# Optimization experiments

Hardware: AMD Instinct MI355X
Metric: run time of the kernel (lower is better)

Reference implementation:

```python
"""Hybrid bidirectional encoder block with parallel head groups (Hymba-style).

Each layer: RMSNorm -> one combined input projection whose columns are split
between two parallel mixer groups that read the same normalised input:
  * group A (512 ch, 8 channel groups): Conformer convolution module
    (GLU -> centred depthwise conv width 31 -> LayerNorm -> swish -> pointwise)
  * group B (8 heads x 64): 2-D neighbourhood attention on a (ROWS, 64) token
    grid, window min(8, ROWS) x 16 clamped at borders, per-head 2-D relative
    position bias.
Each group output gets a per-head RMSNorm and is multiplied by its own SiLU
gate path (Mamba-style widening), the groups are concatenated and sent through
one output projection, then added to the residual. A final RMSNorm follows.

Inputs: x (BATCH, SEQ, D_MODEL) float32 plus per-layer parameters stacked on a
leading DEPTH axis. Output: (BATCH, SEQ, D_MODEL).
"""
import jax, jax.numpy as jnp
from jax import lax

D_MODEL = 1024
BATCH = 2
SEQ = 8192
DEPTH = 1

D_MIX = D_MODEL
CONV_CH = D_MIX // 2
CONV_GROUPS = 8
N_HEADS = 8
HEAD_DIM = 64
ATT_CH = N_HEADS * HEAD_DIM
CONV_WIDTH = 31
GRID_W = 64
MAX_KH = 8
KW = 16
EPS = 1e-6
PROJ_OUT = 3 * CONV_CH + 4 * ATT_CH


def rms_norm(x, g):
    x32 = x.astype(jnp.float32)
    y = x32 * lax.rsqrt(jnp.mean(x32 * x32, axis=-1, keepdims=True) + EPS)
    return (y * g.astype(jnp.float32)).astype(x.dtype)


def layer_norm(x, g, b):
    x32 = x.astype(jnp.float32)
    mu = jnp.mean(x32, axis=-1, keepdims=True)
    var = jnp.mean(jnp.square(x32 - mu), axis=-1, keepdims=True)
    y = (x32 - mu) * lax.rsqrt(var + EPS)
    return (y * g.astype(jnp.float32) + b.astype(jnp.float32)).astype(x.dtype)


def grouped_rms_norm(y, g, n_groups):
    B, T, C = y.shape
    y32 = y.astype(jnp.float32).reshape(B, T, n_groups, C // n_groups)
    y32 = y32 * lax.rsqrt(jnp.mean(y32 * y32, axis=-1, keepdims=True) + EPS)
    return (y32.reshape(B, T, C) * g.astype(jnp.float32)).astype(y.dtype)


def conformer_conv(glu_a, glu_b, dw_w, dw_b, cln_g, cln_b, pw_w, pw_b):
    u = glu_a * jax.nn.sigmoid(glu_b)
    pad = CONV_WIDTH // 2
    u = lax.conv_general_dilated(
        u, dw_w[:, None, :].astype(u.dtype), window_strides=(1,),
        padding=[(pad, pad)], dimension_numbers=("NWC", "WIO", "NWC"),
        feature_group_count=u.shape[-1]) + dw_b
    u = layer_norm(u, cln_g, cln_b)
    u = jax.nn.silu(u)
    return u @ pw_w + pw_b


def neighbourhood_attention(q, k, v, rpb):
    B, T, _ = q.shape
    rows = T // GRID_W
    kh = min(MAX_KH, rows)

    def to_grid(t):
        return t.reshape(B, rows, GRID_W, N_HEADS, HEAD_DIM).transpose(0, 3, 1, 2, 4)

    qg, kg, vg = to_grid(q), to_grid(k), to_grid(v)
    scale = HEAD_DIM ** -0.5

    row_ids = jnp.arange(rows)
    row_start = jnp.clip(row_ids - kh // 2, 0, rows - kh)
    col_ids = jnp.arange(GRID_W)
    col_start = jnp.clip(col_ids - KW // 2, 0, GRID_W - KW)
    col_idx = col_start[:, None] + jnp.arange(KW)[None, :]
    col_rel = col_idx - col_ids[:, None] + (KW - 1)

    def one_row(args):
        r, rs = args
        q_row = lax.dynamic_index_in_dim(qg, r, axis=2, keepdims=False)
        k_rows = lax.dynamic_slice_in_dim(kg, rs, kh, axis=2)
        v_rows = lax.dynamic_slice_in_dim(vg, rs, kh, axis=2)
        k_win = k_rows[:, :, :, col_idx, :]
        v_win = v_rows[:, :, :, col_idx, :]
        s = jnp.einsum("bhwd,bhiwjd->bhwij", q_row, k_win).astype(jnp.float32) * scale
        row_rel = rs + jnp.arange(kh) - r + (MAX_KH - 1)
        bias = rpb[:, row_rel[:, None, None], col_rel[None, :, :]]
        s = s + bias.transpose(0, 2, 1, 3).astype(jnp.float32)[None]
        p = jax.nn.softmax(s.reshape(B, N_HEADS, GRID_W, kh * KW), axis=-1)
        p = p.reshape(B, N_HEADS, GRID_W, kh, KW).astype(v.dtype)
        return jnp.einsum("bhwij,bhiwjd->bhwd", p, v_win)

    out = lax.map(one_row, (row_ids, row_start))
    return out.transpose(1, 0, 3, 2, 4).reshape(B, T, ATT_CH)


def setup_inputs(seed: int = 0) -> dict:
    key = jax.random.key(seed)
    ks = jax.random.split(key, 16)
    f32 = jnp.float32
    nrm = lambda k, s: jax.random.normal(k, s, f32)
    return {
        "x": nrm(ks[0], (BATCH, SEQ, D_MODEL)),
        "ln_g": 1.0 + 0.01 * nrm(ks[1], (DEPTH, D_MODEL)),
        "w_in": nrm(ks[2], (DEPTH, D_MODEL, PROJ_OUT)) * D_MODEL ** -0.5,
        "b_in": 0.01 * nrm(ks[3], (DEPTH, PROJ_OUT)),
        "dw_w": nrm(ks[4], (DEPTH, CONV_WIDTH, CONV_CH)) * CONV_WIDTH ** -0.5,
        "dw_b": 0.01 * nrm(ks[5], (DEPTH, CONV_CH)),
        "cln_g": 1.0 + 0.01 * nrm(ks[6], (DEPTH, CONV_CH)),
        "cln_b": 0.01 * nrm(ks[7], (DEPTH, CONV_CH)),
        "pw_w": nrm(ks[8], (DEPTH, CONV_CH, CONV_CH)) * CONV_CH ** -0.5,
        "pw_b": 0.01 * nrm(ks[9], (DEPTH, CONV_CH)),
        "rpb": 0.02 * nrm(ks[10], (DEPTH, N_HEADS, 2 * MAX_KH - 1, 2 * KW - 1)),
        "gn_conv_g": 1.0 + 0.01 * nrm(ks[11], (DEPTH, CONV_CH)),
        "gn_att_g": 1.0 + 0.01 * nrm(ks[12], (DEPTH, ATT_CH)),
        "w_out": nrm(ks[13], (DEPTH, D_MIX, D_MODEL)) * D_MIX ** -0.5,
        "final_g": 1.0 + 0.01 * nrm(ks[14], (D_MODEL,)),
    }


def reference(x, ln_g, w_in, b_in, dw_w, dw_b, cln_g, cln_b, pw_w, pw_b, rpb,
              gn_conv_g, gn_att_g, w_out, final_g):
    h = x
    cuts = [CONV_CH, 2 * CONV_CH, 3 * CONV_CH, 3 * CONV_CH + ATT_CH,
            3 * CONV_CH + 2 * ATT_CH, 3 * CONV_CH + 3 * ATT_CH]
    for l in range(DEPTH):
        hn = rms_norm(h, ln_g[l])
        proj = hn @ w_in[l] + b_in[l]
        glu_a, glu_b, z_conv, q, k, v, z_att = jnp.split(proj, cuts, axis=-1)
        y_conv = conformer_conv(glu_a, glu_b, dw_w[l], dw_b[l], cln_g[l], cln_b[l],
                                pw_w[l], pw_b[l])
        y_att = neighbourhood_attention(q, k, v, rpb[l])
        y_conv = grouped_rms_norm(y_conv, gn_conv_g[l], CONV_GROUPS) * jax.nn.silu(z_conv)
        y_att = grouped_rms_norm(y_att, gn_att_g[l], N_HEADS) * jax.nn.silu(z_att)
        y = jnp.concatenate([y_conv, y_att], axis=-1)
        h = h + y @ w_out[l]
    return rms_norm(h, final_g)
```

## Files before the change

kernel.hip:

```cpp
#include <hip/hip_runtime.h>
#include <hip/hip_cooperative_groups.h>
#include <cstdio>
#include <cstdint>
namespace cg = cooperative_groups;
namespace pg8 {
#define PG8_LAS __attribute__((address_space(3)))
typedef unsigned short bf16_t;
typedef short bf16x8 __attribute__((ext_vector_type(8)));
typedef float f32x4 __attribute__((ext_vector_type(4)));
typedef unsigned u32x4 __attribute__((ext_vector_type(4)));
constexpr int BM = 256, BK = 64, HALF = 128, HTB = HALF * BK * 2  , STAGE_BYTES = 8 * HTB, NXCD = 8, WGM = 8;

__host__ __device__ __forceinline__ int lds_byte(int r, int c) { const int st = (r >> 4) * 2 + (c >> 5), rr = r & 15, cc = c & 31, ob = rr * 64 + cc * 2; return st * 1024 + (ob ^ (((ob >> 9) & 1) << 5)); }
__host__ __device__ __forceinline__ void stage_rc(int b, int& R, int& C) { const int st = b / 1024, sb = b % 1024, swz = sb ^ (((sb >> 9) & 1) << 5); R = (st >> 1) * 16 + swz / 64; C = (st & 1) * 32 + (swz % 64) / 2; }
__host__ __device__ __forceinline__ int perm32(int rho) { const int n = rho >> 4, i = rho & 15; return 8 * (i >> 2) + 4 * n + (i & 3); }

struct Unit { int pm, pn; };
struct Gemm { const bf16_t* A; const bf16_t* Bt; int M, N, K; };

struct StaticOrder {
    int nM, nN, nwg, G, c;
    __host__ __device__ void init(int M, int N, int G_, int c_) { nM = M / BM; nN = N / BM; nwg = nM * nN; G = G_; c = c_; }
    __host__ __device__ bool next(int i, Unit& u) const {
        const long L = (long)i * G + c; if (L >= nwg) return false;
// ... 135 lines not shown
        PG8_WAIT_V(6); PG8_BAR;
    } else {
        PG8_STAGE(PG8_SB(0, 0), cB, voffB); PG8_STAGE(PG8_SA(0, 0), cA, voffA); PG8_STAGE(PG8_SB(0, 1), cB + hstep, voffB); PG8_STAGE(PG8_SA(0, 1), cA + hstep, voffA);
        if (wr == 1) PG8_BAR;
        PG8_WAIT_V(4); PG8_BAR;
        PG8_STAGE(PG8_SB(1, 0), cB + kstep, voffB); PG8_STAGE(PG8_SA(1, 0), cA + kstep, voffA); PG8_STAGE(PG8_SB(1, 1), cB + hstep + kstep, voffB);
        PG8_WAIT_V(6); PG8_BAR;
    }
    for (;;) {
        const bool has_next = S.next(ui + 1, nxt);
        const char* nA = has_next ? (const char*)g.A + (size_t)nxt.pm * tstep : cA; const char* nB = has_next ? (const char*)g.Bt + (size_t)nxt.pn * tstep : cB;
        for (int t = 0; t < nt; t += 2) {
            const bool last = (t == nt - 2);
            const char* a1 = cA + (size_t)(t + 1) * kstep;
            const char* a2 = last ? nA : cA + (size_t)(t + 2) * kstep; const char* b2 = last ? nB : cB + (size_t)(t + 2) * kstep;
            const char* a3 = a2 + kstep; const char* b3 = b2 + kstep;
            if (last && has_next) S.a_ready(nxt);
            if constexpr (SP2) {
            PG8_LDB(B0, 0, 0); PG8_LDB(B1, 0, 1); PG8_SCHED; PG8_LDA(At, 0, 0); PG8_STAGE(PG8_SA(1, 1), a1 + hstep, voffA);
            PG8_WAIT_V(8); PG8_WAIT_L(0); PG8_BAR; PG8_MMA(0, 0, At, B0); PG8_MMA(0, 1, At, B1); PG8_BAR; PG8_SCHED;
            PG8_LDA(At, 0, 1); PG8_STAGE(PG8_SB(0, 0), b2, voffB); PG8_STAGE(PG8_SB(0, 1), b2 + hstep, voffB); PG8_STAGE(PG8_SA(0, 0), a2, voffA);
            PG8_WAIT_V(8); PG8_WAIT_L(0); PG8_BAR; PG8_MMA(1, 0, At, B0); PG8_MMA(1, 1, At, B1); PG8_BAR; PG8_SCHED;
            PG8_LDB(B0, 1, 0); PG8_LDB(B1, 1, 1); PG8_SCHED; PG8_LDA(At, 1, 0); PG8_STAGE(PG8_SA(0, 1), a2 + hstep, voffA);
            PG8_WAIT_V(8); PG8_WAIT_L(0); PG8_BAR; PG8_MMA(0, 0, At, B0); PG8_MMA(0, 1, At, B1); PG8_BAR; PG8_SCHED;
            PG8_LDA(At, 1, 1); PG8_STAGE(PG8_SB(1, 0), b3, voffB); PG8_STAGE(PG8_SB(1, 1), b3 + hstep, voffB); PG8_STAGE(PG8_SA(1, 0), a3, voffA);
            PG8_WAIT_V(8); PG8_WAIT_L(0); PG8_BAR; PG8_MMA(1, 0, At, B0); PG8_MMA(1, 1, At, B1); PG8_BAR; PG8_SCHED;
            } else {
            PG8_LDB(B0, 0, 0); PG8_SCHED; PG8_LDA(At, 0, 0); PG8_STAGE(PG8_SA(1, 1), a1 + hstep, voffA);
            PG8_WAIT_L(8); PG8_BAR; PG8_WAIT_L(0); PG8_MMA(0, 0, At, B0); PG8_BAR; PG8_SCHED;
            PG8_LDB(B1, 0, 1); PG8_STAGE(PG8_SB(0, 0), b2, voffB);
            PG8_BAR; PG8_WAIT_L(0); PG8_MMA(0, 1, At, B1); PG8_BAR;
            PG8_LDA(At, 0, 1); PG8_STAGE(PG8_SA(0, 0), a2, voffA);
            PG8_BAR; PG8_WAIT_L(0); PG8_MMA(1, 0, At, B0); PG8_BAR; PG8_SCHED;
            PG8_STAGE(PG8_SB(0, 1), b2 + hstep, voffB);
            PG8_WAIT_V(6); PG8_BAR; PG8_MMA(1, 1, At, B1); PG8_BAR;
            PG8_LDB(B0, 1, 0); PG8_SCHED; PG8_LDA(At, 1, 0); PG8_STAGE(PG8_SA(0, 1), a2 + hstep, voffA);
            PG8_WAIT_L(8); PG8_BAR; PG8_WAIT_L(0); PG8_MMA(0, 0, At, B0); PG8_BAR; PG8_SCHED;
            PG8_LDB(B1, 1, 1); PG8_STAGE(PG8_SB(1, 0), b3, voffB);
            PG8_BAR; PG8_WAIT_L(0); PG8_MMA(0, 1, At, B1); PG8_BAR;
            PG8_LDA(At, 1, 1); PG8_STAGE(PG8_SA(1, 0), a3, voffA);
            PG8_BAR; PG8_WAIT_L(0); PG8_MMA(1, 0, At, B0); PG8_BAR; PG8_SCHED;
            PG8_STAGE(PG8_SB(1, 1), b3 + hstep, voffB);
            PG8_WAIT_V(6); PG8_BAR; PG8_MMA(1, 1, At, B1); PG8_BAR;
            }
        }
        if constexpr (ALIGN_EPI) { if (wr == 0) PG8_BAR; }
        if constexpr (!Epi::AFTER_DRAIN) { E(acc, cur, wr, wc, fr, fq); S.done(cur); }
        if (!has_next) break;
#pragma unroll
        for (int a = 0; a < 2; ++a)
#pragma unroll
            for (int b = 0; b < 2; ++b)
#pragma unroll
                for (int m = 0; m < 4; ++m)
#pragma unroll
                    for (int n = 0; n < 2; ++n) acc[a][b][m][n] = (f32x4){0.f, 0.f, 0.f, 0.f};
        cur = nxt; cA = nA; cB = nB; ++ui;
        if constexpr (ALIGN_EPI) { if (wr == 1) PG8_BAR; }
    }
    PG8_WAIT_V(0);
    if constexpr (!ALIGN_EPI) { if (wr == 0) PG8_BAR; }
    PG8_BAR;
    if constexpr (Epi::AFTER_DRAIN) { E.fused(acc, cur, wr, wc, fr, fq, lds, wid, lane); S.done(cur); }
#undef PG8_SA
#undef PG8_SB
#undef PG8_STAGE
#undef PG8_LDA
#undef PG8_LDB
#undef PG8_MMA
#undef PG8_WAIT_V
#undef PG8_WAIT_L
#undef PG8_BAR
#undef PG8_SCHED
}
}

#ifndef MK_LAUNCHES
#define MK_LAUNCHES 1
#endif
#ifndef REP_P0
#define REP_P0 1
#endif
#ifndef REP_P1
#define REP_P1 1
#endif
#ifndef REP_P3
#define REP_P3 1
#endif
typedef unsigned short bf16;
typedef short bf16x8 __attribute__((ext_vector_type(8)));
typedef short s16x4 __attribute__((ext_vector_type(4)));
typedef float f32x4 __attribute__((ext_vector_type(4)));
typedef float f32x16 __attribute__((ext_vector_type(16)));
typedef unsigned u32x4 __attribute__((ext_vector_type(4)));
typedef unsigned u32x2 __attribute__((ext_vector_type(2)));
#define LASX __attribute__((address_space(3)))

constexpr int BATCH = 2, SEQ = 8192, D = 1024, M = BATCH * SEQ, NPROJ = 3584;
constexpr float EPS = 1e-6f;
constexpr size_t MiB = 1u << 20;
constexpr size_t WS_WIN = 1 * MiB, WS_WOUT = 9 * MiB, WS_PW = 11 * MiB, WS_BIAS = 12 * MiB, WS_RSTD = 12 * MiB + 65536, WS_SSP = 13 * MiB;
constexpr size_t WS_XB = 16 * MiB, WS_P = 48 * MiB, WS_Y = 144 * MiB, WS_END = 176 * MiB;
constexpr size_t PBUF = (size_t)M * 512;
constexpr int LDS_BYTES = 147456;
constexpr int NTHREADS = 512, NWAVES = 8;

__device__ __forceinline__ float bf_lo(unsigned u) { return __builtin_bit_cast(float, u << 16); }
__device__ __forceinline__ float bf_hi(unsigned u) { return __builtin_bit_cast(float, u & 0xffff0000u); }
__device__ __forceinline__ unsigned pkbf(float lo, float hi) { unsigned r; asm("v_cvt_pk_bf16_f32 %0, %1, %2" : "=v"(r) : "v"(lo), "v"(hi)); return r; }
__device__ __forceinline__ float wave_sum(float v) {
#pragma unroll
    for (int o = 1; o < 64; o <<= 1) v += __shfl_xor(v, o);
    return v;
}
#define LDS_WAIT() asm volatile("s_waitcnt lgkmcnt(0)" ::: "memory")

__device__ __forceinline__ int colmap(int n) {
    if (n >= 1024) return n;
    if (n < 512) return 256 * (n >> 7) + (n & 127);
    n -= 512; return 256 * (n >> 7) + 128 + (n & 127);
}
__device__ __forceinline__ void transpose_item(const float* __restrict__ W, const float* __restrict__ g, int K, int N, bf16* WT, int mode, float* scr, int item, int lane) {
    const int nblk = N / 32, kb = item / nblk, nb = item % nblk, k0 = 64 * kb, n0 = 32 * nb;
#pragma unroll 8
    for (int i = 0; i < 32; ++i) { const int kk = 2 * i + (lane >> 5); float v = W[(size_t)(k0 + kk) * N + n0 + (lane & 31)]; if (g) v *= g[k0 + kk]; scr[kk * 33 + (lane & 31)] = v; }
    LDS_WAIT();
    const int c = lane & 7; const int row_off = (mode == 1) ? colmap(n0) : n0;
#pragma unroll
    for (int j = 0; j < 4; ++j) { const int n = (lane >> 3) + 8 * j; const float* s = scr + (8 * c) * 33 + n;
        u32x4 o; o.x = pkbf(s[0 * 33], s[1 * 33]); o.y = pkbf(s[2 * 33], s[3 * 33]); o.z = pkbf(s[4 * 33], s[5 * 33]); o.w = pkbf(s[6 * 33], s[7 * 33]);
        if (mode == 2) {
            const int k8 = (k0 >> 3) + c, T = nb, ks = k8 >> 1, ln = n + 32 * (k8 & 1);
            *(u32x4*)(WT + ((size_t)(T * (K >> 4) + ks) * 64 + ln) * 8) = o;
        } else *(u32x4*)(WT + (size_t)(row_off + n) * K + k0 + 8 * c) = o; }
    LDS_WAIT();
}

struct Args { const float* in[15]; float* out; unsigned char* ws; int ph_lo, ph_hi; int pad0, pad1; };

__device__ __forceinline__ void p0_prologue(unsigned char* lds, const Args& a, int G) {
    const int tid = threadIdx.x, lane = tid & 63, wave = tid >> 6;
    const float* x = a.in[0]; const float* ln_g = a.in[1]; const float* w_in = a.in[2]; const float* b_in = a.in[3];
    const float* pw_w = a.in[8]; const float* w_out = a.in[13];
    bf16* Wt_in = (bf16*)(a.ws + WS_WIN); bf16* Wt_out = (bf16*)(a.ws + WS_WOUT); bf16* Wt_pw = (bf16*)(a.ws + WS_PW);
    float* biasp = (float*)(a.ws + WS_BIAS); float* rstd = (float*)(a.ws + WS_RSTD); bf16* XB = (bf16*)(a.ws + WS_XB);
    float* scr = (float*)(lds + wave * 16384);
    const int gw = blockIdx.x * NWAVES + wave, NGW = G * NWAVES;
    constexpr int I_IN = (D / 64) * (NPROJ / 32), I_OUT = (D / 64) * (D / 32), I_PW = (512 / 64) * (512 / 32);
    for (int it = gw; it < I_IN + I_OUT + I_PW; it += NGW) {
        int r = it;
        if (r < I_IN) { transpose_item(w_in, ln_g, D, NPROJ, Wt_in, 1, scr, r, lane); continue; } r -= I_IN;
        if (r < I_OUT) { transpose_item(w_out, nullptr, D, D, Wt_out, 0, scr, r, lane); continue; } r -= I_OUT;
        transpose_item(pw_w, nullptr, 512, 512, Wt_pw, 2, scr, r, lane);
    }
    for (int n = blockIdx.x * NTHREADS + tid; n < NPROJ; n += G * NTHREADS) biasp[colmap(n)] = b_in[n];
    for (int m = gw; m < M; m += NGW) {
        const f32x4* xr = (const f32x4*)(x + (size_t)m * D) + lane;
        f32x4 v[4]; float s = 0.f;
#pragma unroll
        for (int j = 0; j < 4; ++j) { v[j] = xr[64 * j]; s += (v[j].x * v[j].x + v[j].y * v[j].y) + (v[j].z * v[j].z + v[j].w * v[j].w); }
        s = wave_sum(s);
        if (lane == 0) rstd[m] = 1.0f / sqrtf(s * (1.0f / D) + EPS);
        u32x2* o8 = (u32x2*)(XB + (size_t)m * D) + lane;
#pragma unroll
        for (int j = 0; j < 4; ++j) { u32x2 o; o.x = pkbf(v[j].x, v[j].y); o.y = pkbf(v[j].z, v[j].w); o8[64 * j] = o; }
    }
}

constexpr int CV_W_PITCH = 144, CV_W_BYTES = 512 * CV_W_PITCH;
constexpr int CV_VN_OFF = CV_W_BYTES, CV_VN_PITCH = 1040;
static_assert(CV_VN_OFF + 32 * CV_VN_PITCH <= LDS_BYTES && 62 * 1024 <= CV_W_BYTES, "conv LDS map");

__device__ __forceinline__ void conv_unit(unsigned char* lds, int unit, const bf16* __restrict__ U, const bf16* __restrict__ ZC, const float* __restrict__ dw_w, const float* __restrict__ dw_b,
                                          const float* __restrict__ cln_g, const float* __restrict__ cln_b, const bf16* __restrict__ pw_t, const float* __restrict__ pw_b,
                                          const float* __restrict__ gn_g, bf16* __restrict__ Y) {
    int tid = threadIdx.x; asm volatile("" : "+v"(tid));
    const int lane = tid & 63, w = __builtin_amdgcn_readfirstlane(tid >> 6);
    const int b = unit >> 8, tok0 = (unit & 255) * 32;
    const size_t rowbase = (size_t)b * SEQ;
    {
        u32x4 hv[8];
#pragma unroll
        for (int i = 0; i < 8; ++i) {
            const int idx = tid + i * NTHREADS, row = idx >> 6, ch = idx & 63, t = tok0 - 15 + row;
            const int tc = min(max(t, 0), SEQ - 1);
            hv[i] = *(const u32x4*)(U + (rowbase + tc) * 512 + ch * 8);
            if (t < 0 || t >= SEQ) hv[i] = (u32x4){0u, 0u, 0u, 0u};
        }
#pragma unroll
        for (int i = 0; i < 8; ++i) { const int idx = tid + i * NTHREADS, row = idx >> 6, ch = idx & 63; if (row < 62) *(u32x4*)(lds + row * 1024 + ch * 16) = hv[i]; }
    }
    const int cp = tid & 255, th = tid >> 8;
    typedef float f32x2 __attribute__((ext_vector_type(2)));
    f32x2 wv[31];
#pragma unroll
    for (int j = 0; j < 31; ++j) wv[j] = *(const f32x2*)(dw_w + j * 512 + 2 * cp);
    const f32x2 bb = *(const f32x2*)(dw_b + 2 * cp);
    __syncthreads();
    {
#pragma unroll 1
        for (int hf = 0; hf < 2; ++hf) {
            f32x2 uv[38];
            const unsigned char* up = lds + (16 * th + 8 * hf) * 1024 + cp * 4;
#pragma unroll
            for (int i = 0; i < 38; ++i) { const unsigned uu = *(const unsigned*)(up + i * 1024); uv[i] = (f32x2){bf_lo(uu), bf_hi(uu)}; }
            unsigned char* vp = lds + CV_VN_OFF + (16 * th + 8 * hf) * CV_VN_PITCH + cp * 4;
#pragma unroll
            for (int o = 0; o < 8; ++o) {
                f32x2 acc2 = bb;
#pragma unroll
                for (int j = 0; j < 31; ++j) acc2 = __builtin_elementwise_fma(wv[j], uv[o + j], acc2);
                *(unsigned*)(vp + o * CV_VN_PITCH) = pkbf(acc2.x, acc2.y);
                if (o & 1) __builtin_amdgcn_sched_barrier(0);
            }
        }
    }
    __syncthreads();
    {
        const f32x4 g0 = *(const f32x4*)(cln_g + 8 * lane), g1 = *(const f32x4*)(cln_g + 8 * lane + 4);
        const f32x4 c0 = *(const f32x4*)(cln_b + 8 * lane), c1 = *(const f32x4*)(cln_b + 8 * lane + 4);
#pragma unroll
        for (int tt = 0; tt < 4; ++tt) {
            unsigned char* p = lds + CV_VN_OFF + (4 * w + tt) * CV_VN_PITCH + lane * 16;
            const u32x4 raw = *(const u32x4*)p;
            float v[8] = {bf_lo(raw.x), bf_hi(raw.x), bf_lo(raw.y), bf_hi(raw.y), bf_lo(raw.z), bf_hi(raw.z), bf_lo(raw.w), bf_hi(raw.w)};
            float s = 0.f;
#pragma unroll
            for (int e = 0; e < 8; ++e) s += v[e];
            const float mean = wave_sum(s) * (1.0f / 512.0f);
            float q = 0.f;
#pragma unroll
            for (int e = 0; e < 8; ++e) { v[e] -= mean; q += v[e] * v[e]; }
            const float rstd = 1.0f / sqrtf(wave_sum(q) * (1.0f / 512.0f) + EPS);
            const float gg[8] = {g0[0], g0[1], g0[2], g0[3], g1[0], g1[1], g1[2], g1[3]};
            const float cc[8] = {c0[0], c0[1], c0[2], c0[3], c1[0], c1[1], c1[2], c1[3]};
#pragma unroll
            for (int e = 0; e < 8; ++e) { const float n = v[e] * rstd * gg[e] + cc[e]; v[e] = n * pg8::sigmoidf_(n); }
            u32x4 o; o.x = pkbf(v[0], v[1]); o.y = pkbf(v[2], v[3]); o.z = pkbf(v[4], v[5]); o.w = pkbf(v[6], v[7]);
            *(u32x4*)p = o;
        }
    }
    __syncthreads();
    const int r32 = lane & 31, h2 = lane >> 5;
    f32x16 acc[2];
#pragma unroll
    for (int a = 0; a < 2; ++a)
#pragma unroll
        for (int e = 0; e < 16; ++e) acc[a][e] = 0.f;
    {
        const unsigned char* wp0 = (const unsigned char*)pw_t + (size_t)(2 * w) * 32768 + lane * 16;
        const unsigned char* wp1 = wp0 + 32768;
        const unsigned char* bp = lds + CV_VN_OFF + r32 * CV_VN_PITCH + 16 * h2;
        u32x4 wA[8], wB[8];
#define CV_LD(dst, off) do { _Pragma("unroll") for (int ss = 0; ss < 4; ++ss) { dst[2 * ss] = *(const u32x4*)(wp0 + (off) + ss * 1024); dst[2 * ss + 1] = *(const u32x4*)(wp1 + (off) + ss * 1024); } } while (0)
#define CV_MM(src, off) do { _Pragma("unroll") for (int ss = 0; ss < 4; ++ss) { const bf16x8 bfr = *(const bf16x8*)(bp + (off) + ss * 32); \
            acc[0] = __builtin_amdgcn_mfma_f32_32x32x16_bf16(__builtin_bit_cast(bf16x8, src[2 * ss]), bfr, acc[0], 0, 0, 0); \
            acc[1] = __builtin_amdgcn_mfma_f32_32x32x16_bf16(__builtin_bit_cast(bf16x8, src[2 * ss + 1]), bfr, acc[1], 0, 0, 0); } } while (0)
        CV_LD(wA, 0);
#pragma unroll 1
        for (int g2 = 0; g2 < 4; ++g2) {
            CV_LD(wB, 4096);
            CV_MM(wA, 0);
            wp0 += 8192; wp1 += 8192;
            if (g2 < 3) CV_LD(wA, 0);
            CV_MM(wB, 128);
            bp += 256;
        }
#undef CV_LD
#undef CV_MM
    }
    const size_t row = rowbase + tok0 + r32;
    float ss = 0.f;
#pragma unroll
    for (int a = 0; a < 2; ++a)
#pragma unroll
        for (int rg = 0; rg < 4; ++rg) {
            const f32x4 pb = *(const f32x4*)(pw_b + 64 * w + 32 * a + 8 * rg + 4 * h2);
#pragma unroll
            for (int j = 0; j < 4; ++j) { const float v = acc[a][4 * rg + j] + pb[j]; acc[a][4 * rg + j] = v; ss += v * v; }
        }
    ss += __shfl_xor(ss, 32);
    const float rstd = 1.0f / sqrtf(ss * (1.0f / 64.0f) + EPS);
#pragma unroll
    for (int a = 0; a < 2; ++a)
#pragma unroll
        for (int rg = 0; rg < 4; ++rg) {
            const int oc0 = 64 * w + 32 * a + 8 * rg + 4 * h2;
            const f32x4 g = *(const f32x4*)(gn_g + oc0);
            const u32x2 z = *(const u32x2*)(ZC + row * 512 + oc0);
            u32x2 o;
            o.x = pkbf(acc[a][4 * rg + 0] * rstd * g[0] * bf_lo(z.x), acc[a][4 * rg + 1] * rstd * g[1] * bf_hi(z.x));
            o.y = pkbf(acc[a][4 * rg + 2] * rstd * g[2] * bf_lo(z.y), acc[a][4 * rg + 3] * rstd * g[3] * bf_hi(z.y));
            *(u32x2*)(Y + row * 1024 + oc0) = o;
        }
    __syncthreads();
}

constexpr int AT_RPB_OFF = 2 * 8 * 64 * 128;
static_assert(AT_RPB_OFF + 2 * 465 * 4 <= LDS_BYTES - 16, "attention LDS map");
__device__ __forceinline__ s16x4 vtr(const unsigned char* p) {
    typedef short v4i16_t __attribute__((ext_vector_type(4)));
    return __builtin_bit_cast(s16x4, __builtin_amdgcn_ds_read_tr16_b64_v4i16((LASX v4i16_t*)p));
}
__device__ __forceinline__ void attn_unit(unsigned char* lds, int unit, const bf16* __restrict__ Q, const bf16* __restrict__ K, const bf16* __restrict__ V, const bf16* __restrict__ ZA,
                                          const float* __restrict__ rpb, const float* __restrict__ gn_g, bf16* __restrict__ Y) {
    int tid = threadIdx.x; asm volatile("" : "+v"(tid));
    const int lane = tid & 63, w = __builtin_amdgcn_readfirstlane(tid >> 6);
    const int b = unit >> 9, hp = (unit >> 7) & 3, r = unit & 127;
    const int rs = min(max(r - 4, 0), 120);
    const size_t rowbase = (size_t)b * SEQ;
#pragma unroll
    for (int hb = 0; hb < 2; ++hb) {
        u32x4 vv[8];
#pragma unroll
        for (int k = 0; k < 8; ++k) {
            const int idx = tid + (hb * 8 + k) * NTHREADS, tr = idx >> 4, c16 = idx & 15, i = tr >> 6, tok = tr & 63;
            vv[k] = *(const u32x4*)(V + (rowbase + (size_t)(rs + i) * 64 + tok) * 512 + hp * 128 + c16 * 8);
        }
#pragma unroll
        for (int k = 0; k < 8; ++k) {
            const int idx = tid + (hb * 8 + k) * NTHREADS, tr = idx >> 4, c16 = idx & 15, tok = tr & 63, head = c16 >> 3, ch = c16 & 7;
            *(u32x4*)(lds + head * 65536 + tr * 128 + (((ch >> 1) ^ ((tok >> 1) & 3)) << 5) + ((ch & 1) << 4)) = vv[k];
        }
    }
    for (int idx = tid; idx < 930; idx += NTHREADS) ((float*)(lds + AT_RPB_OFF))[idx] = rpb[hp * 930 + idx];
    __syncthreads();
    const int hl = w >> 2, c = w & 3, h = 2 * hp + hl;
    const int wc0 = (c == 0) ? 0 : (c == 1) ? 8 : (c == 2) ? 24 : 32;
    const int l16 = lane & 15, g = lane >> 4;
    const size_t tq = rowbase + (size_t)r * 64 + 16 * c + l16;
    const bf16x8 qf0 = *(const bf16x8*)(Q + tq * 512 + h * 64 + 8 * g), qf1 = *(const bf16x8*)(Q + tq * 512 + h * 64 + 32 + 8 * g);
    f32x4 st[8][2];
#pragma unroll
    for (int i = 0; i < 8; ++i)
#pragma unroll
        for (int hh = 0; hh < 2; ++hh) {
            const bf16* kp = K + (rowbase + (size_t)(rs + i) * 64 + wc0 + 16 * hh + l16) * 512 + h * 64 + 8 * g;
            const bf16x8 k0 = *(const bf16x8*)kp, k1 = *(const bf16x8*)(kp + 32);
            f32x4 z = {0.f, 0.f, 0.f, 0.f};
            z = __builtin_amdgcn_mfma_f32_16x16x32_bf16(k0, qf0, z, 0, 0, 0);
            z = __builtin_amdgcn_mfma_f32_16x16x32_bf16(k1, qf1, z, 0, 0, 0);
            st[i][hh] = z;
        }
    const int wq = 16 * c + l16, cs = min(max(wq - 8, 0), 48);
    const float* tbl = (const float*)(lds + AT_RPB_OFF) + hl * 465;
    float mx = -1e30f;
#pragma unroll
    for (int i = 0; i < 8; ++i) {
        const int rowoff = (rs + i - r + 7) * 31 - wq + 15;
#pragma unroll
        for (int hh = 0; hh < 2; ++hh)
#pragma unroll
            for (int j = 0; j < 4; ++j) {
                const int kc = wc0 + 16 * hh + 4 * g + j;
                const bool inw = (kc >= cs) && (kc < cs + 16);
                const float bias = tbl[inw ? rowoff + kc : 0];
                const float s = inw ? st[i][hh][j] + bias : -1e30f;
                st[i][hh][j] = s; mx = fmaxf(mx, s);
            }
    }
    mx = fmaxf(mx, __shfl_xor(mx, 16)); mx = fmaxf(mx, __shfl_xor(mx, 32));
    float sum = 0.f;
#pragma unroll
    for (int i = 0; i < 8; ++i)
#pragma unroll
        for (int hh = 0; hh < 2; ++hh)
#pragma unroll
            for (int j = 0; j < 4; ++j) { const float p = __builtin_amdgcn_exp2f((st[i][hh][j] - mx) * 1.4426950408889634f); st[i][hh][j] = p; sum += p; }
    sum += __shfl_xor(sum, 16); sum += __shfl_xor(sum, 32);
    const unsigned char* vb = lds + hl * 65536;
    const int qq = l16 >> 2, pp = l16 & 3;
    const int key0 = wc0 + 4 * g + qq, sw = (key0 >> 1) & 3;
    f32x4 o[4];
#pragma unroll
    for (int ht = 0; ht < 4; ++ht) o[ht] = (f32x4){0.f, 0.f, 0.f, 0.f};
#pragma unroll
    for (int i = 0; i < 8; ++i) {
        u32x4 pw; pw.x = pkbf(st[i][0][0], st[i][0][1]); pw.y = pkbf(st[i][0][2], st[i][0][3]); pw.z = pkbf(st[i][1][0], st[i][1][1]); pw.w = pkbf(st[i][1][2], st[i][1][3]);
        const bf16x8 pf = __builtin_bit_cast(bf16x8, pw);
#pragma unroll
        for (int ht = 0; ht < 4; ++ht) {
            const unsigned char* a0 = vb + (i * 64 + key0) * 128 + ((ht ^ sw) << 5) + 8 * pp;
            const s16x4 lo = vtr(a0), hi = vtr(a0 + 16 * 128);
            const bf16x8 vf = __builtin_shufflevector(lo, hi, 0, 1, 2, 3, 4, 5, 6, 7);
            o[ht] = __builtin_amdgcn_mfma_f32_16x16x32_bf16(vf, pf, o[ht], 0, 0, 0);
        }
    }
    const float inv = 1.0f / sum;
    float ss = 0.f;
#pragma unroll
    for (int ht = 0; ht < 4; ++ht)
#pragma unroll
        for (int j = 0; j < 4; ++j) { const float v = o[ht][j] * inv; o[ht][j] = v; ss += v * v; }
    ss += __shfl_xor(ss, 16); ss += __shfl_xor(ss, 32);
    const float rstd = 1.0f / sqrtf(ss * (1.0f / 64.0f) + EPS);
#pragma unroll
    for (int ht = 0; ht < 4; ++ht) {
        const int ch = h * 64 + 16 * ht + 4 * g;
        const f32x4 gg = *(const f32x4*)(gn_g + ch);
        const u32x2 z = *(const u32x2*)(ZA + tq * 512 + ch);
        u32x2 ov;
        ov.x = pkbf(o[ht][0] * rstd * gg[0] * bf_lo(z.x), o[ht][1] * rstd * gg[1] * bf_hi(z.x));
        ov.y = pkbf(o[ht][2] * rstd * gg[2] * bf_lo(z.y), o[ht][3] * rstd * gg[3] * bf_hi(z.y));
        *(u32x2*)(Y + tq * 1024 + 512 + ch) = ov;
    }
    __syncthreads();
}

#define LAS __attribute__((address_space(3)))
#define XB_TMO      128
#define XB_XCNT(j)  (256  + 64 * (j))
#define XB_XSUB(j)  (1280 + 64 * (j))
#define XB_XGEN(j)  (2304 + 64 * (j))
#define XB_TOP      3328
#define XB_TOPGEN   3392
#define XCD_BAR_WORDS 3456
#define XB_SPIN_CAP (1u << 18)

__device__ __forceinline__ unsigned xb_ld(unsigned* p)              { return __hip_atomic_load(p, __ATOMIC_RELAXED, __HIP_MEMORY_SCOPE_AGENT); }
__device__ __forceinline__ unsigned xb_add(unsigned* p, unsigned v) { return __hip_atomic_fetch_add(p, v, __ATOMIC_RELAXED, __HIP_MEMORY_SCOPE_AGENT); }
__device__ __forceinline__ unsigned xb_xcc_id() { return (unsigned)__builtin_amdgcn_s_getreg((3 << 11) | 20) & 0xFu; }
#define XB_SPIN(cond, bar) do { unsigned _sp = 0; while (cond) { __builtin_amdgcn_s_sleep(1); \
    if ((++_sp & 255u) == 0u) { if (xb_ld(&(bar)[XB_TMO])) break; if (_sp > XB_SPIN_CAP) { atomicAdd(&(bar)[XB_TMO], 1u); break; } } } } while (0)

struct XcdBarrier {
    unsigned* bar; unsigned x;
    volatile LAS unsigned* st;
};

__device__ __forceinline__ XcdBarrier xcd_barrier_post(unsigned* bar, volatile LAS unsigned* st) {
    XcdBarrier b; b.bar = bar; b.x = xb_xcc_id(); b.st = st;
    if (threadIdx.x == 0) (void)xb_add(&bar[XB_XCNT(b.x)], 1u);
    return b;
}
__device__ __forceinline__ void xcd_barrier_complete(unsigned* bar, unsigned x, unsigned& nloc, unsigned& nx) {
    const unsigned G = gridDim.x * gridDim.y * gridDim.z;
    unsigned sum, cnt, mine, sp = 0u;
    for (;;) {
        sum = 0u; cnt = 0u; mine = 0u;
#pragma unroll
        for (unsigned j = 0; j < 16; ++j) { const unsigned c = xb_ld(&bar[XB_XCNT(j)]); sum += c; cnt += (c > 0u) ? 1u : 0u; mine = (j == x) ? c : mine; }
        if (sum == G) break;
        __builtin_amdgcn_s_sleep(1);
        if ((++sp & 255u) == 0u) { if (xb_ld(&bar[XB_TMO])) break; if (sp > XB_SPIN_CAP) { atomicAdd(&bar[XB_TMO], 1u); break; } }
    }
    nloc = mine > 0u ? mine : 1u; nx = cnt > 0u ? cnt : 1u;
}

__device__ __forceinline__ void xcd_barrier(const XcdBarrier& b) {
    asm volatile("s_waitcnt vmcnt(0)" ::: "memory");
    __syncthreads();
    if (threadIdx.x == 0) {
        unsigned* bar = b.bar;
        __builtin_amdgcn_s_waitcnt(0);
        unsigned nloc = b.st[0], nx = b.st[1];
        if (nloc == 0u) { xcd_barrier_complete(bar, b.x, nloc, nx); b.st[0] = nloc; b.st[1] = nx; }
        const unsigned old = xb_add(&bar[XB_XSUB(b.x)], 1u);
        const unsigned gen = old / nloc;
        if (old + 1u == (gen + 1u) * nloc) {
            __builtin_amdgcn_fence(__ATOMIC_RELEASE, "agent");
            asm volatile("s_waitcnt vmcnt(0)" ::: "memory");
            const unsigned og = xb_add(&bar[XB_TOP], 1u);
            const unsigned tg = og / nx;
            if (og + 1u == (tg + 1u) * nx) xb_add(&bar[XB_TOPGEN], 1u);
            else XB_SPIN(xb_ld(&bar[XB_TOPGEN]) == tg, bar);
            __builtin_amdgcn_fence(__ATOMIC_ACQUIRE, "agent");
            xb_add(&bar[XB_XGEN(b.x)], 1u);
            asm volatile("s_waitcnt vmcnt(0)" ::: "memory");
        } else {
            XB_SPIN(xb_ld(&bar[XB_XGEN(b.x)]) == gen, bar);
            __builtin_amdgcn_fence(__ATOMIC_ACQUIRE, "agent");
            asm volatile("s_waitcnt vmcnt(0)" ::: "memory");
        }
    }
    __syncthreads();
}

__global__ void __launch_bounds__(NTHREADS, 2) fwd_mega(Args a) {
    extern __shared__ __attribute__((aligned(16))) unsigned char lds[];
    cg::grid_group grid = cg::this_grid();
    volatile LAS unsigned* bst = (volatile LAS unsigned*)((LAS unsigned char*)lds + LDS_BYTES - 16);
    if (threadIdx.x < 4) bst[threadIdx.x] = 0u;
    __syncthreads();
    XcdBarrier bar = xcd_barrier_post((unsigned*)a.ws, bst);
    const int G = gridDim.x, tid = threadIdx.x, lane = tid & 63, wave = tid >> 6;
    const int lo = a.ph_lo, hi = a.ph_hi;
    unsigned char* ws = a.ws;
    bf16* P = (bf16*)(ws + WS_P); bf16* Yb = (bf16*)(ws + WS_Y);
#define IN(k) (lo <= (k) && (k) < hi)
#define SEAM(k) do { if (IN(k) && IN((k) + 1)) { if (lo < 0) grid.sync(); xcd_barrier(bar); } } while (0)
#ifndef SKIP_P0
    if (IN(0)) p0_prologue(lds, a, G);
#if REP_P0 > 1
    if (IN(0)) p0_prologue(lds, a, G);
#endif
#endif
    SEAM(0);
#ifndef SKIP_P1
    if (IN(1)) {
        pg8::Gemm g{(const pg8::bf16_t*)(ws + WS_XB), (const pg8::bf16_t*)(ws + WS_WIN), M, NPROJ, D};
        pg8::RepOrder<REP_P1> S; S.init(M, NPROJ, G, (int)blockIdx.x);
        pg8::EpiIn E{(pg8::bf16_t*)P, (const float*)(ws + WS_BIAS), (const float*)(ws + WS_RSTD), PBUF};
        pg8::gemm_phase<pg8::EpiIn, pg8::RepOrder<REP_P1>, true, true>((PG8_LAS unsigned char*)lds, g, S, E);
    }
#endif
    SEAM(1);
    if (IN(2)) {
        const int vcu = (G % 8 == 0) ? (int)(blockIdx.x % 8) * (G / 8) + (int)blockIdx.x / 8 : (int)blockIdx.x;
#ifndef REP_CONV
#define REP_CONV 1
#endif
#ifndef REP_ATTN
#define REP_ATTN 1
#endif
#ifndef SKIP_CONV
        for (int u = vcu; u < 512; u += G) {
            conv_unit(lds, u, P, P + PBUF, a.in[4], a.in[5], a.in[6], a.in[7], (const bf16*)(ws + WS_PW), a.in[9], a.in[11], Yb);
#if REP_CONV > 1
            conv_unit(lds, u, P, P + PBUF, a.in[4], a.in[5], a.in[6], a.in[7], (const bf16*)(ws + WS_PW), a.in[9], a.in[11], Yb);
#endif
        }
#endif
#ifndef SKIP_ATTN
        for (int u = vcu; u < 1024; u += G) {
            attn_unit(lds, u, P + 2 * PBUF, P + 3 * PBUF, P + 4 * PBUF, P + 5 * PBUF, a.in[10], a.in[12], Yb);
#if REP_ATTN > 1
            attn_unit(lds, u, P + 2 * PBUF, P + 3 * PBUF, P + 4 * PBUF, P + 5 * PBUF, a.in[10], a.in[12], Yb);
#endif
        }
#endif
    }
    SEAM(2);
#ifndef SKIP_P3
    if (IN(3)) {
        pg8::Gemm g{(const pg8::bf16_t*)Yb, (const pg8::bf16_t*)(ws + WS_WOUT), M, D, D};
        pg8::RepOrder<REP_P3> S; S.init(M, D, G, (int)blockIdx.x);
        pg8::EpiOut E{a.in[0], a.out, (float*)(ws + WS_SSP)};
        pg8::gemm_phase<pg8::EpiOut, pg8::RepOrder<REP_P3>, true, true>((PG8_LAS unsigned char*)lds, g, S, E);
    }
#endif
    SEAM(3);
    if (IN(4)) {
        const float* ssp = (const float*)(ws + WS_SSP); const float* fg = a.in[14];
        f32x4 gv[4];
#pragma unroll
        for (int j = 0; j < 4; ++j) gv[j] = *((const f32x4*)fg + lane + 64 * j);
        for (int m = blockIdx.x * NWAVES + wave; m < M; m += G * NWAVES) {
            float s = (lane < 16) ? ssp[(size_t)m * 16 + lane] : 0.f;
            s = wave_sum(s);
            const float rstd = 1.0f / sqrtf(s * (1.0f / D) + EPS);
            f32x4* o = (f32x4*)(a.out + (size_t)m * D) + lane;
#pragma unroll
            for (int j = 0; j < 4; ++j) { f32x4 v = o[64 * j]; v = v * rstd * gv[j]; o[64 * j] = v; }
        }
    }
#undef IN
#undef SEAM
}

extern "C" void kernel_launch(void* const* d_in, const int* in_sizes, int n_in, void* d_out, int out_size, void* d_ws, size_t ws_size, hipStream_t stream) {
    static int grid = 0;
    if (grid == 0) {
        if (n_in != 15 || in_sizes[0] != M * D || out_size != M * D || ws_size < WS_END) { fprintf(stderr, "kernel_launch: unexpected shapes (n_in %d, in0 %d, out %d, ws %zu)\n", n_in, n_in > 0 ? in_sizes[0] : -1, out_size, ws_size); grid = -1; return; }
        int dev = 0, cus = 0, per_cu = 0;
        hipGetDevice(&dev);
        hipDeviceGetAttribute(&cus, hipDeviceAttributeMultiprocessorCount, dev);
        if (hipFuncSetAttribute((const void*)fwd_mega, hipFuncAttributeMaxDynamicSharedMemorySize, LDS_BYTES) != hipSuccess) { fprintf(stderr, "kernel_launch: hipFuncSetAttribute failed\n"); grid = -1; return; }
        if (hipOccupancyMaxActiveBlocksPerMultiprocessor(&per_cu, (const void*)fwd_mega, NTHREADS, LDS_BYTES) != hipSuccess || per_cu < 1) { fprintf(stderr, "kernel_launch: occupancy query says %d blocks per CU\n", per_cu); per_cu = 1; }
        (void)hipGetLastError();
        grid = cus * per_cu;
    }
    if (grid < 0) return;
    if (hipMemsetAsync(d_ws, 0, 16384, stream) != hipSuccess) { fprintf(stderr, "kernel_launch: hipMemsetAsync failed\n"); return; }
    Args a{};
    for (int i = 0; i < 15; ++i) a.in[i] = (const float*)d_in[i];
    a.out = (float*)d_out; a.ws = (unsigned char*)d_ws;
#if MK_LAUNCHES == 1
    a.ph_lo = 0; a.ph_hi = 5;
    void* args[] = {&a};
    hipError_t e = hipLaunchCooperativeKernel((const void*)fwd_mega, dim3(grid), dim3(NTHREADS), args, LDS_BYTES, stream);
    if (e != hipSuccess) fprintf(stderr, "kernel_launch: cooperative launch failed: %s (grid %d)\n", hipGetErrorString(e), grid);
#else
    for (int k = 0; k < 5; ++k) {
        a.ph_lo = k; a.ph_hi = k + 1;
        hipLaunchKernelGGL(fwd_mega, dim3(grid), dim3(NTHREADS), LDS_BYTES, stream, a);
    }
#endif
}
```

Baseline: 384.4 us.

## Process four query rows per attention unit with a rolling LDS V window

Each attention work unit now covers four consecutive query rows instead of one. V is held in LDS as a ring buffer indexed by row mod 8, so moving to the next query row loads only one new key row, and that load is prefetched into registers while the current row computes. This cuts redundant global V loads and LDS fills (previously 8 rows per query row). In exchange there are 4x fewer units (256), which may leave the grid underfilled, and the row loop serialises work inside each block with extra barriers.

```diff
diff --git a/kernel.hip b/kernel.hip
--- a/kernel.hip
+++ b/kernel.hip
@@ -461,109 +461,129 @@
     typedef short v4i16_t __attribute__((ext_vector_type(4)));
     return __builtin_bit_cast(s16x4, __builtin_amdgcn_ds_read_tr16_b64_v4i16((LASX v4i16_t*)p));
 }
-__device__ __forceinline__ void attn_unit(unsigned char* lds, int unit, const bf16* __restrict__ Q, const bf16* __restrict__ K, const bf16* __restrict__ V, const bf16* __restrict__ ZA,
-                                          const float* __restrict__ rpb, const float* __restrict__ gn_g, bf16* __restrict__ Y) {
+__device__ __forceinline__ void attn_group(unsigned char* lds, int grp, const bf16* __restrict__ Q, const bf16* __restrict__ K, const bf16* __restrict__ V, const bf16* __restrict__ ZA,
+                                           const float* __restrict__ rpb, const float* __restrict__ gn_g, bf16* __restrict__ Y) {
     int tid = threadIdx.x; asm volatile("" : "+v"(tid));
     const int lane = tid & 63, w = __builtin_amdgcn_readfirstlane(tid >> 6);
-    const int b = unit >> 9, hp = (unit >> 7) & 3, r = unit & 127;
-    const int rs = min(max(r - 4, 0), 120);
+    const int b = grp >> 7, hp = (grp >> 5) & 3, r0 = (grp & 31) * 4;
     const size_t rowbase = (size_t)b * SEQ;
-#pragma unroll
-    for (int hb = 0; hb < 2; ++hb) {
-        u32x4 vv[8];
-#pragma unroll
-        for (int k = 0; k < 8; ++k) {
-            const int idx = tid + (hb * 8 + k) * NTHREADS, tr = idx >> 4, c16 = idx & 15, i = tr >> 6, tok = tr & 63;
-            vv[k] = *(const u32x4*)(V + (rowbase + (size_t)(rs + i) * 64 + tok) * 512 + hp * 128 + c16 * 8);
-        }
-#pragma unroll
-        for (int k = 0; k < 8; ++k) {
-            const int idx = tid + (hb * 8 + k) * NTHREADS, tr = idx >> 4, c16 = idx & 15, tok = tr & 63, head = c16 >> 3, ch = c16 & 7;
-            *(u32x4*)(lds + head * 65536 + tr * 128 + (((ch >> 1) ^ ((tok >> 1) & 3)) << 5) + ((ch & 1) << 4)) = vv[k];
-        }
-    }
-    for (int idx = tid; idx < 930; idx += NTHREADS) ((float*)(lds + AT_RPB_OFF))[idx] = rpb[hp * 930 + idx];
+    const bf16* Vh = V + hp * 128;
+    {
+        const int rs0 = min(max(r0 - 4, 0), 120);
+#pragma unroll
+        for (int hb = 0; hb < 2; ++hb) {
+            u32x4 vv[8];
+#pragma unroll
+            for (int k = 0; k < 8; ++k) {
+                const int idx = tid + (hb * 8 + k) * NTHREADS, tr = idx >> 4, c16 = idx & 15, i = tr >> 6, tok = tr & 63;
+                vv[k] = *(const u32x4*)(Vh + (rowbase + (size_t)(rs0 + i) * 64 + tok) * 512 + c16 * 8);
+            }
+#pragma unroll
+            for (int k = 0; k < 8; ++k) {
+                const int idx = tid + (hb * 8 + k) * NTHREADS, tr = idx >> 4, c16 = idx & 15, i = tr >> 6, tok = tr & 63, head = c16 >> 3, ch = c16 & 7;
+                *(u32x4*)(lds + head * 65536 + ((rs0 + i) & 7) * 8192 + tok * 128 + (((ch >> 1) ^ ((tok >> 1) & 3)) << 5) + ((ch & 1) << 4)) = vv[k];
+            }
+        }
+        for (int idx = tid; idx < 930; idx += NTHREADS) ((float*)(lds + AT_RPB_OFF))[idx] = rpb[hp * 930 + idx];
+    }
     __syncthreads();
     const int hl = w >> 2, c = w & 3, h = 2 * hp + hl;
     const int wc0 = (c == 0) ? 0 : (c == 1) ? 8 : (c == 2) ? 24 : 32;
     const int l16 = lane & 15, g = lane >> 4;
-    const size_t tq = rowbase + (size_t)r * 64 + 16 * c + l16;
-    const bf16x8 qf0 = *(const bf16x8*)(Q + tq * 512 + h * 64 + 8 * g), qf1 = *(const bf16x8*)(Q + tq * 512 + h * 64 + 32 + 8 * g);
-    f32x4 st[8][2];
-#pragma unroll
-    for (int i = 0; i < 8; ++i)
-#pragma unroll
-        for (int hh = 0; hh < 2; ++hh) {
-            const bf16* kp = K + (rowbase + (size_t)(rs + i) * 64 + wc0 + 16 * hh + l16) * 512 + h * 64 + 8 * g;
-            const bf16x8 k0 = *(const bf16x8*)kp, k1 = *(const bf16x8*)(kp + 32);
-            f32x4 z = {0.f, 0.f, 0.f, 0.f};
-            z = __builtin_amdgcn_mfma_f32_16x16x32_bf16(k0, qf0, z, 0, 0, 0);
-            z = __builtin_amdgcn_mfma_f32_16x16x32_bf16(k1, qf1, z, 0, 0, 0);
-            st[i][hh] = z;
-        }
     const int wq = 16 * c + l16, cs = min(max(wq - 8, 0), 48);
     const float* tbl = (const float*)(lds + AT_RPB_OFF) + hl * 465;
-    float mx = -1e30f;
-#pragma unroll
-    for (int i = 0; i < 8; ++i) {
-        const int rowoff = (rs + i - r + 7) * 31 - wq + 15;
-#pragma unroll
-        for (int hh = 0; hh < 2; ++hh)
-#pragma unroll
-            for (int j = 0; j < 4; ++j) {
-                const int kc = wc0 + 16 * hh + 4 * g + j;
-                const bool inw = (kc >= cs) && (kc < cs + 16);
-                const float bias = tbl[inw ? rowoff + kc : 0];
-                const float s = inw ? st[i][hh][j] + bias : -1e30f;
-                st[i][hh][j] = s; mx = fmaxf(mx, s);
-            }
-    }
-    mx = fmaxf(mx, __shfl_xor(mx, 16)); mx = fmaxf(mx, __shfl_xor(mx, 32));
-    float sum = 0.f;
-#pragma unroll
-    for (int i = 0; i < 8; ++i)
-#pragma unroll
-        for (int hh = 0; hh < 2; ++hh)
-#pragma unroll
-            for (int j = 0; j < 4; ++j) { const float p = __builtin_amdgcn_exp2f((st[i][hh][j] - mx) * 1.4426950408889634f); st[i][hh][j] = p; sum += p; }
-    sum += __shfl_xor(sum, 16); sum += __shfl_xor(sum, 32);
     const unsigned char* vb = lds + hl * 65536;
     const int qq = l16 >> 2, pp = l16 & 3;
     const int key0 = wc0 + 4 * g + qq, sw = (key0 >> 1) & 3;
-    f32x4 o[4];
-#pragma unroll
-    for (int ht = 0; ht < 4; ++ht) o[ht] = (f32x4){0.f, 0.f, 0.f, 0.f};
-#pragma unroll
-    for (int i = 0; i < 8; ++i) {
-        u32x4 pw; pw.x = pkbf(st[i][0][0], st[i][0][1]); pw.y = pkbf(st[i][0][2], st[i][0][3]); pw.z = pkbf(st[i][1][0], st[i][1][1]); pw.w = pkbf(st[i][1][2], st[i][1][3]);
-        const bf16x8 pf = __builtin_bit_cast(bf16x8, pw);
+#pragma unroll 1
+    for (int kstep = 0; kstep < 4; ++kstep) {
+        const int r = r0 + kstep, rs = min(max(r - 4, 0), 120), rsn = min(max(r - 3, 0), 120);
+        const bool pf = (kstep < 3) && (rsn != rs);
+        u32x4 nv[2];
+        if (pf) {
+#pragma unroll
+            for (int p = 0; p < 2; ++p) { const int idx = tid + p * NTHREADS, tok = idx >> 4, c16 = idx & 15; nv[p] = *(const u32x4*)(Vh + (rowbase + (size_t)(rsn + 7) * 64 + tok) * 512 + c16 * 8); }
+        }
+        const size_t tq = rowbase + (size_t)r * 64 + 16 * c + l16;
+        const bf16x8 qf0 = *(const bf16x8*)(Q + tq * 512 + h * 64 + 8 * g), qf1 = *(const bf16x8*)(Q + tq * 512 + h * 64 + 32 + 8 * g);
+        f32x4 st[8][2];
+#pragma unroll
+        for (int i = 0; i < 8; ++i)
+#pragma unroll
+            for (int hh = 0; hh < 2; ++hh) {
+                const bf16* kp = K + (rowbase + (size_t)(rs + i) * 64 + wc0 + 16 * hh + l16) * 512 + h * 64 + 8 * g;
+                const bf16x8 k0 = *(const bf16x8*)kp, k1 = *(const bf16x8*)(kp + 32);
+                f32x4 z = {0.f, 0.f, 0.f, 0.f};
+                z = __builtin_amdgcn_mfma_f32_16x16x32_bf16(k0, qf0, z, 0, 0, 0);
+                z = __builtin_amdgcn_mfma_f32_16x16x32_bf16(k1, qf1, z, 0, 0, 0);
+                st[i][hh] = z;
+            }
+        float mx = -1e30f;
+#pragma unroll
+        for (int i = 0; i < 8; ++i) {
+            const int rowoff = (rs + i - r + 7) * 31 - wq + 15;
+#pragma unroll
+            for (int hh = 0; hh < 2; ++hh)
+#pragma unroll
+                for (int j = 0; j < 4; ++j) {
+                    const int kc = wc0 + 16 * hh + 4 * g + j;
+                    const bool inw = (kc >= cs) && (kc < cs + 16);
+                    const float bias = tbl[inw ? rowoff + kc : 0];
+                    const float sv = inw ? st[i][hh][j] + bias : -1e30f;
+                    st[i][hh][j] = sv; mx = fmaxf(mx, sv);
+                }
+        }
+        mx = fmaxf(mx, __shfl_xor(mx, 16)); mx = fmaxf(mx, __shfl_xor(mx, 32));
+        float sum = 0.f;
+#pragma unroll
+        for (int i = 0; i < 8; ++i)
+#pragma unroll
+            for (int hh = 0; hh < 2; ++hh)
+#pragma unroll
+                for (int j = 0; j < 4; ++j) { const float p = __builtin_amdgcn_exp2f((st[i][hh][j] - mx) * 1.4426950408889634f); st[i][hh][j] = p; sum += p; }
+        sum += __shfl_xor(sum, 16); sum += __shfl_xor(sum, 32);
+        f32x4 o[4];
+#pragma unroll
+        for (int ht = 0; ht < 4; ++ht) o[ht] = (f32x4){0.f, 0.f, 0.f, 0.f};
+#pragma unroll
+        for (int i = 0; i < 8; ++i) {
+            u32x4 pw; pw.x = pkbf(st[i][0][0], st[i][0][1]); pw.y = pkbf(st[i][0][2], st[i][0][3]); pw.z = pkbf(st[i][1][0], st[i][1][1]); pw.w = pkbf(st[i][1][2], st[i][1][3]);
+            const bf16x8 pf8 = __builtin_bit_cast(bf16x8, pw);
+            const unsigned char* vrow = vb + ((rs + i) & 7) * 8192 + key0 * 128 + 8 * pp;
+#pragma unroll
+            for (int ht = 0; ht < 4; ++ht) {
+                const unsigned char* a0 = vrow + ((ht ^ sw) << 5);
+                const s16x4 lo = vtr(a0), hi = vtr(a0 + 16 * 128);
+                const bf16x8 vf = __builtin_shufflevector(lo, hi, 0, 1, 2, 3, 4, 5, 6, 7);
+                o[ht] = __builtin_amdgcn_mfma_f32_16x16x32_bf16(vf, pf8, o[ht], 0, 0, 0);
+            }
+        }
+        const float inv = 1.0f / sum;
+        float ss = 0.f;
+#pragma unroll
+        for (int ht = 0; ht < 4; ++ht)
+#pragma unroll
+            for (int j = 0; j < 4; ++j) { const float v = o[ht][j] * inv; o[ht][j] = v; ss += v * v; }
+        ss += __shfl_xor(ss, 16); ss += __shfl_xor(ss, 32);
+        const float rstd = 1.0f / sqrtf(ss * (1.0f / 64.0f) + EPS);
 #pragma unroll
         for (int ht = 0; ht < 4; ++ht) {
-            const unsigned char* a0 = vb + (i * 64 + key0) * 128 + ((ht ^ sw) << 5) + 8 * pp;
-            const s16x4 lo = vtr(a0), hi = vtr(a0 + 16 * 128);
-            const bf16x8 vf = __builtin_shufflevector(lo, hi, 0, 1, 2, 3, 4, 5, 6, 7);
-            o[ht] = __builtin_amdgcn_mfma_f32_16x16x32_bf16(vf, pf, o[ht], 0, 0, 0);
-        }
-    }
-    const float inv = 1.0f / sum;
-    float ss = 0.f;
-#pragma unroll
-    for (int ht = 0; ht < 4; ++ht)
-#pragma unroll
-        for (int j = 0; j < 4; ++j) { const float v = o[ht][j] * inv; o[ht][j] = v; ss += v * v; }
-    ss += __shfl_xor(ss, 16); ss += __shfl_xor(ss, 32);
-    const float rstd = 1.0f / sqrtf(ss * (1.0f / 64.0f) + EPS);
-#pragma unroll
-    for (int ht = 0; ht < 4; ++ht) {
-        const int ch = h * 64 + 16 * ht + 4 * g;
-        const f32x4 gg = *(const f32x4*)(gn_g + ch);
-        const u32x2 z = *(const u32x2*)(ZA + tq * 512 + ch);
-        u32x2 ov;
-        ov.x = pkbf(o[ht][0] * rstd * gg[0] * bf_lo(z.x), o[ht][1] * rstd * gg[1] * bf_hi(z.x));
-        ov.y = pkbf(o[ht][2] * rstd * gg[2] * bf_lo(z.y), o[ht][3] * rstd * gg[3] * bf_hi(z.y));
-        *(u32x2*)(Y + tq * 1024 + 512 + ch) = ov;
-    }
-    __syncthreads();
+            const int ch = h * 64 + 16 * ht + 4 * g;
+            const f32x4 gg = *(const f32x4*)(gn_g + ch);
+            const u32x2 z = *(const u32x2*)(ZA + tq * 512 + ch);
+            u32x2 ov;
+            ov.x = pkbf(o[ht][0] * rstd * gg[0] * bf_lo(z.x), o[ht][1] * rstd * gg[1] * bf_hi(z.x));
+            ov.y = pkbf(o[ht][2] * rstd * gg[2] * bf_lo(z.y), o[ht][3] * rstd * gg[3] * bf_hi(z.y));
+            *(u32x2*)(Y + tq * 1024 + 512 + ch) = ov;
+        }
+        __syncthreads();
+        if (pf) {
+#pragma unroll
+            for (int p = 0; p < 2; ++p) { const int idx = tid + p * NTHREADS, tok = idx >> 4, c16 = idx & 15, head = c16 >> 3, ch = c16 & 7;
+                *(u32x4*)(lds + head * 65536 + ((rsn + 7) & 7) * 8192 + tok * 128 + (((ch >> 1) ^ ((tok >> 1) & 3)) << 5) + ((ch & 1) << 4)) = nv[p]; }
+            __syncthreads();
+        }
+    }
 }
 
 #define LAS __attribute__((address_space(3)))
@@ -681,10 +701,10 @@
         }
 #endif
 #ifndef SKIP_ATTN
-        for (int u = vcu; u < 1024; u += G) {
-            attn_unit(lds, u, P + 2 * PBUF, P + 3 * PBUF, P + 4 * PBUF, P + 5 * PBUF, a.in[10], a.in[12], Yb);
+        for (int u = vcu; u < 256; u += G) {
+            attn_group(lds, u, P + 2 * PBUF, P + 3 * PBUF, P + 4 * PBUF, P + 5 * PBUF, a.in[10], a.in[12], Yb);
 #if REP_ATTN > 1
-            attn_unit(lds, u, P + 2 * PBUF, P + 3 * PBUF, P + 4 * PBUF, P + 5 * PBUF, a.in[10], a.in[12], Yb);
+            attn_group(lds, u, P + 2 * PBUF, P + 3 * PBUF, P + 4 * PBUF, P + 5 * PBUF, a.in[10], a.in[12], Yb);
 #endif
         }
 #endif
```

After: 377.2 us. No clear change (-1.9%).
